# Kernel tuning notes

Measured on AMD Instinct MI355X. Metric: run time of the kernel, lower is better.

Reference implementation:

```python
"""Hybrid decoder trunk, DEPTH layers, causal everywhere.
Even layers: pre-RMSNorm -> ONE combined input projection whose columns are split between
  (A) multi-scale retention heads (chunkwise recurrent form, RetNet) and
  (B) dilated sliding-window attention heads (LongNet mixture of (window, dilation) patterns),
  outputs concatenated -> ONE output projection -> residual.
Odd layers: pre-RMSNorm -> (C) sliding-window GQA with learned attention sinks -> residual.
Every layer: pre-RMSNorm -> squared-ReLU MLP -> residual.
Inputs: x (BATCH, SEQ, D_MODEL) float32, positions (BATCH, SEQ) int32, per-layer weights.
Output: (BATCH, SEQ, D_MODEL).
"""
import math
import jax, jax.numpy as jnp
from jax import lax
import numpy as np


D_MODEL = 1024
BATCH = 4
SEQ = 4096
DEPTH = 2

HEAD_DIM = 64
BLOCK = 128
EPS = 1e-6
RET_HEADS = 4
RET_QK_DIM = 64
RET_V_DIM = 128
RET_CHUNK = 128
RET_THETA = 10000.0
DIL_HEADS = 8
DIL_PATTERNS = ((128, 1), (512, 4), (2048, 16))
SWA_Q_HEADS = 16
SWA_KV_HEADS = 4
SWA_WINDOW = 128
ROPE_THETA = 500000.0
ROPE_DIMS = HEAD_DIM // 4
D_FF = 4 * D_MODEL
EVEN_SPLITS = (RET_HEADS * RET_QK_DIM, RET_HEADS * RET_QK_DIM, RET_HEADS * RET_V_DIM, RET_HEADS * RET_V_DIM,
               DIL_HEADS * HEAD_DIM, DIL_HEADS * HEAD_DIM, DIL_HEADS * HEAD_DIM)
EVEN_IN = sum(EVEN_SPLITS)
EVEN_MIX = RET_HEADS * RET_V_DIM + DIL_HEADS * HEAD_DIM
SWA_SPLITS = (SWA_Q_HEADS * HEAD_DIM, SWA_KV_HEADS * HEAD_DIM, SWA_KV_HEADS * HEAD_DIM)
SWA_IN = sum(SWA_SPLITS)
SWA_MIX = SWA_Q_HEADS * HEAD_DIM


def rmsnorm(x, g):
    xf = x.astype(jnp.float32)
    y = xf * lax.rsqrt(jnp.mean(xf * xf, axis=-1, keepdims=True) + EPS)
    return (y * g.astype(jnp.float32)).astype(x.dtype)


def to_heads(t, n_heads):
    b, s, _ = t.shape
    return t.reshape(b, s, n_heads, -1).transpose(0, 2, 1, 3)


def from_heads(t):
    b, h, s, d = t.shape
    return t.transpose(0, 2, 1, 3).reshape(b, s, h * d)


def rope(x, pos, n_rot, theta):
    half = n_rot // 2
    inv = jnp.power(jnp.float32(theta), -jnp.arange(half, dtype=jnp.float32) * (2.0 / n_rot))
    ang = pos.astype(jnp.float32)[:, None, :, None] * inv
    cos, sin = jnp.cos(ang), jnp.sin(ang)
    xf = x.astype(jnp.float32)
    x1, x2, rest = xf[..., :half], xf[..., half:n_rot], xf[..., n_rot:]
    return jnp.concatenate([x1 * cos - x2 * sin, x2 * cos + x1 * sin, rest], axis=-1)


def banded_attn(q, k, v, max_dist, sinks=None):
    '''Causal banded softmax attention: query t sees keys at distance 0..max_dist.
    q: (B,Hk,G,L,d); k, v: (B,Hk,L,d); sinks: optional (Hk,G) logits added to the denominator.
    Returns output (B,Hk,G,L,d) float32 and log-denominator (B,Hk,G,L).'''
    b, hk, g, L, d = q.shape
    bs = math.gcd(L, BLOCK)
    nb = L // bs
    P = max_dist
    kp = jnp.pad(k.astype(jnp.float32), ((0, 0), (0, 0), (P, 0), (0, 0)))
    vp = jnp.pad(v.astype(jnp.float32), ((0, 0), (0, 0), (P, 0), (0, 0)))
    idx = (jnp.arange(nb) * bs)[:, None] + jnp.arange(bs + P)[None, :]
    kb = kp[:, :, idx]
    vb = vp[:, :, idx]
    qb = q.astype(jnp.float32).reshape(b, hk, g, nb, bs, d)
    s = jnp.einsum('bhgnqd,bhnkd->bhgnqk', qb, kb) * (d ** -0.5)
    qpos = jnp.arange(L).reshape(nb, bs)
    kpos = idx - P
    dist = qpos[:, :, None] - kpos[:, None, :]
    valid = (dist >= 0) & (dist <= max_dist) & (kpos[:, None, :] >= 0)
    s = jnp.where(valid, s, -jnp.inf)
    m = jnp.max(s, axis=-1, keepdims=True)
    if sinks is not None:
        sk = sinks.astype(jnp.float32).reshape(1, hk, g, 1, 1, 1)
        m = jnp.maximum(m, sk)
    p = jnp.exp(s - m)
    den = jnp.sum(p, axis=-1, keepdims=True)
    if sinks is not None:
        den = den + jnp.exp(sk - m)
    o = jnp.einsum('bhgnqk,bhnkd->bhgnqd', p, vb) / den
    lse = (m + jnp.log(den))[..., 0]
    return o.reshape(b, hk, g, L, d), lse.reshape(b, hk, g, L)


def dilated_attention(q, k, v):
    '''LongNet-style mixture of dilated causal sliding windows. q,k,v: (B,H,S,d) float32.
    For (w, r): keys at distances 0, r, 2r, ..., w, gathered by stride (residue classes mod r).
    Pattern outputs combined with weights proportional to their softmax denominators.'''
    b, h, S, d = q.shape
    outs, lses = [], []
    for w, r in DIL_PATTERNS:
        L = S // r
        def split(t):
            return t.reshape(b, h, L, r, d).transpose(0, 1, 3, 2, 4).reshape(b, h * r, L, d)
        o, lse = banded_attn(split(q)[:, :, None], split(k), split(v), w // r)
        outs.append(o[:, :, 0].reshape(b, h, r, L, d).transpose(0, 1, 3, 2, 4).reshape(b, h, S, d))
        lses.append(lse[:, :, 0].reshape(b, h, r, L).transpose(0, 1, 3, 2).reshape(b, h, S))
    wts = jax.nn.softmax(jnp.stack(lses, axis=0), axis=0)
    return jnp.sum(wts[..., None] * jnp.stack(outs, axis=0), axis=0)


def retention(q, k, v):
    '''Chunkwise-recurrent multi-scale retention. q,k: (B,H,S,dk) float32 (rotated, k pre-scaled),
    v: (B,H,S,dv). out_t = sum_{s<=t} gamma_h^(t-s) (q_t . k_s) v_s.'''
    b, h, S, dk = q.shape
    dv = v.shape[-1]
    C = math.gcd(S, RET_CHUNK)
    nc = S // C
    log_gamma = jnp.log1p(-jnp.exp2(-5.0 - jnp.arange(h, dtype=jnp.float32)))
    qc = q.reshape(b, h, nc, C, dk)
    kc = k.reshape(b, h, nc, C, dk)
    vc = v.astype(jnp.float32).reshape(b, h, nc, C, dv)
    i = jnp.arange(C, dtype=jnp.float32)
    diff = i[:, None] - i[None, :]
    decay = jnp.where(diff >= 0, jnp.exp(log_gamma[:, None, None] * jnp.maximum(diff, 0.0)), 0.0)
    scores = jnp.einsum('bhncd,bhnkd->bhnck', qc, kc) * decay[None, :, None]
    o_inner = jnp.einsum('bhnck,bhnkv->bhncv', scores, vc)
    xi = jnp.exp(log_gamma[:, None] * (i + 1.0))
    zeta = jnp.exp(log_gamma[:, None] * (C - 1.0 - i))
    chunk_decay = jnp.exp(log_gamma * C)
    kz = kc * zeta[None, :, None, :, None]

    def step(R, inp):
        q_n, kz_n, v_n = inp
        o = jnp.einsum('bhcd,bhdv->bhcv', q_n, R)
        R = R * chunk_decay[None, :, None, None] + jnp.einsum('bhcd,bhcv->bhdv', kz_n, v_n)
        return R, o

    R0 = jnp.zeros((b, h, dk, dv), jnp.float32)
    _, o_cross = lax.scan(step, R0, (qc.transpose(2, 0, 1, 3, 4), kz.transpose(2, 0, 1, 3, 4),
                                     vc.transpose(2, 0, 1, 3, 4)))
    o_cross = o_cross.transpose(1, 2, 0, 3, 4) * xi[None, :, None, :, None]
    return (o_inner + o_cross).reshape(b, h, S, dv)


def even_mixer(h, positions, w_in, w_out, gn_gain, q_gain, k_gain):
    proj = h @ w_in
    cuts = [int(c) for c in np.cumsum(EVEN_SPLITS)[:-1]]
    rq, rk, rv, rg, dq, dk, dv = jnp.split(proj, cuts, axis=-1)
    rq = rope(to_heads(rq, RET_HEADS), positions, RET_QK_DIM, RET_THETA)
    rk = rope(to_heads(rk, RET_HEADS), positions, RET_QK_DIM, RET_THETA) * (RET_QK_DIM ** -0.5)
    ro = retention(rq, rk, to_heads(rv, RET_HEADS))
    mu = jnp.mean(ro, axis=-1, keepdims=True)
    var = jnp.mean(jnp.square(ro - mu), axis=-1, keepdims=True)
    ro = (ro - mu) * lax.rsqrt(var + EPS) * gn_gain.astype(jnp.float32)[None, :, None, :]
    ra = jax.nn.silu(rg.astype(jnp.float32)) * from_heads(ro)
    dq = rope(rmsnorm(to_heads(dq, DIL_HEADS), q_gain), positions, ROPE_DIMS, ROPE_THETA)
    dk = rope(rmsnorm(to_heads(dk, DIL_HEADS), k_gain), positions, ROPE_DIMS, ROPE_THETA)
    da = from_heads(dilated_attention(dq, dk, to_heads(dv, DIL_HEADS).astype(jnp.float32)))
    mixed = jnp.concatenate([ra, da], axis=-1).astype(h.dtype)
    return mixed @ w_out


def swa_mixer(h, positions, w_qkv, b_qkv, w_out, q_gain, k_gain, sinks):
    b, S, _ = h.shape
    g = SWA_Q_HEADS // SWA_KV_HEADS
    proj = h @ w_qkv + b_qkv
    cuts = [int(c) for c in np.cumsum(SWA_SPLITS)[:-1]]
    q, k, v = jnp.split(proj, cuts, axis=-1)
    q = rope(rmsnorm(to_heads(q, SWA_Q_HEADS), q_gain), positions, ROPE_DIMS, ROPE_THETA)
    k = rope(rmsnorm(to_heads(k, SWA_KV_HEADS), k_gain), positions, ROPE_DIMS, ROPE_THETA)
    v = to_heads(v, SWA_KV_HEADS)
    q = q.reshape(b, SWA_KV_HEADS, g, S, HEAD_DIM)
    o, _ = banded_attn(q, k, v, SWA_WINDOW - 1, sinks.reshape(SWA_KV_HEADS, g))
    o = o.reshape(b, SWA_Q_HEADS, S, HEAD_DIM)
    return from_heads(o).astype(h.dtype) @ w_out


def sq_relu_mlp(h, w_up, w_down):
    return jnp.square(jax.nn.relu(h @ w_up)) @ w_down


def setup_inputs(seed: int = 0) -> dict:
    key = jax.random.key(seed)
    ks = jax.random.split(key, 20)
    ne, no = (DEPTH + 1) // 2, DEPTH // 2
    f32 = jnp.float32

    def w(k, shape, fan_in):
        return jax.random.normal(k, shape, f32) * (fan_in ** -0.5)

    def gain(k, shape):
        return 1.0 + 0.05 * jax.random.normal(k, shape, f32)

    return {
        'x': jax.random.normal(ks[0], (BATCH, SEQ, D_MODEL), f32),
        'positions': jnp.broadcast_to(jnp.arange(SEQ, dtype=jnp.int32), (BATCH, SEQ)),
        'norm_mix': gain(ks[1], (DEPTH, D_MODEL)),
        'norm_mlp': gain(ks[2], (DEPTH, D_MODEL)),
        'mlp_w_up': w(ks[3], (DEPTH, D_MODEL, D_FF), D_MODEL),
        'mlp_w_down': w(ks[4], (DEPTH, D_FF, D_MODEL), D_FF),
        'hyb_w_in': w(ks[5], (ne, D_MODEL, EVEN_IN), D_MODEL),
        'hyb_w_out': w(ks[6], (ne, EVEN_MIX, D_MODEL), EVEN_MIX),
        'ret_gn_gain': gain(ks[7], (ne, RET_HEADS, RET_V_DIM)),
        'dil_q_gain': gain(ks[8], (ne, HEAD_DIM)),
        'dil_k_gain': gain(ks[9], (ne, HEAD_DIM)),
        'swa_w_qkv': w(ks[10], (no, D_MODEL, SWA_IN), D_MODEL),
        'swa_b_qkv': 0.02 * jax.random.normal(ks[11], (no, SWA_IN), f32),
        'swa_w_out': w(ks[12], (no, SWA_MIX, D_MODEL), SWA_MIX),
        'swa_q_gain': gain(ks[13], (no, HEAD_DIM)),
        'swa_k_gain': gain(ks[14], (no, HEAD_DIM)),
        'swa_sinks': 0.5 * jax.random.normal(ks[15], (no, SWA_Q_HEADS), f32),
    }


def reference(x, positions, norm_mix, norm_mlp, mlp_w_up, mlp_w_down, hyb_w_in, hyb_w_out,
              ret_gn_gain, dil_q_gain, dil_k_gain, swa_w_qkv, swa_b_qkv, swa_w_out,
              swa_q_gain, swa_k_gain, swa_sinks):
    for layer in range(DEPTH):
        i = layer // 2
        h = rmsnorm(x, norm_mix[layer])
        if layer % 2 == 0:
            x = x + even_mixer(h, positions, hyb_w_in[i], hyb_w_out[i], ret_gn_gain[i],
                               dil_q_gain[i], dil_k_gain[i])
        else:
            x = x + swa_mixer(h, positions, swa_w_qkv[i], swa_b_qkv[i], swa_w_out[i],
                              swa_q_gain[i], swa_k_gain[i], swa_sinks[i])
        h = rmsnorm(x, norm_mlp[layer])
        x = x + sq_relu_mlp(h, mlp_w_up[layer], mlp_w_down[layer])
    return x
```

## Files before the change

kernel.hip:

```cpp
#include <hip/hip_runtime.h>
#include <hip/hip_cooperative_groups.h>
#include <cstdio>
#include <cstdint>
namespace cg = cooperative_groups;
namespace pg8 {
#define PG8_LAS __attribute__((address_space(3)))
typedef unsigned short bf16_t;
typedef short bf16x8 __attribute__((ext_vector_type(8)));
typedef float f32x4 __attribute__((ext_vector_type(4)));
typedef unsigned u32x4 __attribute__((ext_vector_type(4)));
constexpr int BM = 256, BK = 64, HALF = 128, HTB = HALF * BK * 2  , STAGE_BYTES = 8 * HTB, NXCD = 8, WGM = 8;

__host__ __device__ __forceinline__ int lds_byte(int r, int c) { const int st = (r >> 4) * 2 + (c >> 5), rr = r & 15, cc = c & 31, ob = rr * 64 + cc * 2; return st * 1024 + (ob ^ (((ob >> 9) & 1) << 5)); }
__host__ __device__ __forceinline__ void stage_rc(int b, int& R, int& C) { const int st = b / 1024, sb = b % 1024, swz = sb ^ (((sb >> 9) & 1) << 5); R = (st >> 1) * 16 + swz / 64; C = (st & 1) * 32 + (swz % 64) / 2; }
__host__ __device__ __forceinline__ int perm32(int rho) { const int n = rho >> 4, i = rho & 15; return 8 * (i >> 2) + 4 * n + (i & 3); }

struct Unit { int pm, pn; };
struct Gemm { const bf16_t* A; const bf16_t* Bt; int M, N, K; };

struct StaticOrder {
    int nM, nN, nwg, G, c;
    __host__ __device__ void init(int M, int N, int G_, int c_) { nM = M / BM; nN = N / BM; nwg = nM * nN; G = G_; c = c_; }
    __host__ __device__ bool next(int i, Unit& u) const {
        const long L = (long)i * G + c; if (L >= nwg) return false;
// ... 134 lines not shown
#endif
#define GAS __attribute__((address_space(1)))
#define LAS __attribute__((address_space(3)))
#define DI __device__ __forceinline__
typedef unsigned short bf16;
typedef unsigned v4u __attribute__((ext_vector_type(4)));
typedef unsigned v2u __attribute__((ext_vector_type(2)));
typedef float f32x4 __attribute__((ext_vector_type(4)));
typedef float f32x16 __attribute__((ext_vector_type(16)));
typedef short bf16x8 __attribute__((ext_vector_type(8)));
typedef short s16x4 __attribute__((ext_vector_type(4)));
#define MFMA32(a, b, c) __builtin_amdgcn_mfma_f32_32x32x16_bf16((a), (b), (c), 0, 0, 0)

constexpr int NWAVES = 8, NTHR = 512;
constexpr int BATCH = 4, SEQ = 4096, D = 1024, M = BATCH * SEQ, FF = 4096;
constexpr int NIN = 3072, NQKV = 1536, NRET = 1536;
constexpr float EPS = 1e-6f;
constexpr float LOG2E = 1.4426950408889634f, LN2 = 0.6931471805599453f;
constexpr float QSCALE = 0.125f * LOG2E;

constexpr size_t MiB = 1u << 20;
constexpr size_t WS_BAR = 512 * 1024, WS_GRP = WS_BAR + 16384, WS_BAR_BYTES = 32768, WS_XID = WS_BAR + 32768;
constexpr size_t WS_SS = 0;
constexpr size_t WS_WIN = 1 * MiB, WS_WOUT = 7 * MiB, WS_UP0 = 9 * MiB, WS_UP1 = 17 * MiB, WS_DN0 = 25 * MiB, WS_DN1 = 33 * MiB, WS_QKV = 41 * MiB, WS_SWO = 44 * MiB;
constexpr size_t WS_ROPER = 46 * MiB, WS_ROPED = 50 * MiB, WS_LSE = 51 * MiB;
constexpr size_t WS_XA = 53 * MiB;
constexpr size_t WS_PROJ = 85 * MiB;
constexpr size_t WS_DIL = 133 * MiB;
constexpr size_t WS_XB = 85 * MiB;
constexpr size_t WS_HID = 117 * MiB;
constexpr size_t WS_AO = WS_XA;
constexpr size_t WS_OP = 181 * MiB;
constexpr size_t WS_SB = 229 * MiB;
constexpr size_t WS_END = 245 * MiB;
constexpr int LDS_BYTES = 147456;

DI unsigned pk2(float lo, float hi) { return pg8::cvt_pk_bf16(lo, hi); }
DI float bf_lo(unsigned u) { return __uint_as_float(u << 16); }
DI float bf_hi(unsigned u) { return __uint_as_float(u & 0xffff0000u); }
DI int crow(int i, int h) { return (i & 3) + 8 * (i >> 2) + 4 * h; }
DI bf16x8 pack8(const f32x16& x, int s) {
    v4u p; p.x = pk2(x[8 * s], x[8 * s + 1]); p.y = pk2(x[8 * s + 2], x[8 * s + 3]); p.z = pk2(x[8 * s + 4], x[8 * s + 5]); p.w = pk2(x[8 * s + 6], x[8 * s + 7]);
    return __builtin_bit_cast(bf16x8, p);
// ... 31 lines not shown
                for (int bj = 0; bj < 2; ++bj) {
                    f32x4 v0 = acc[ai][bj][m][0] * s + bv[bj][0], v1 = acc[ai][bj][m][1] * s + bv[bj][1];
                    if (ACT == 1) {
#pragma unroll
                        for (int e = 0; e < 4; ++e) { const float a = fmaxf(v0[e], 0.f), b = fmaxf(v1[e], 0.f); v0[e] = a * a; v1[e] = b * b; }
                    }
                    v4u w; w.x = pk2(v0[0], v0[1]); w.y = pk2(v0[2], v0[3]); w.z = pk2(v1[0], v1[1]); w.w = pk2(v1[2], v1[3]);
                    *(v4u*)(rowp + bj * 128) = w;
                }
            }
    }
};

template <int LAYER> struct EpiProj {
    static constexpr bool PERM = true, AFTER_DRAIN = false;
    bf16* O; const float* ss; const float* bias; const float* ropeR; const float* ropeD; const float* qg; const float* kg; bf16* Odil;
    __device__ __forceinline__ void operator()(const pg8::f32x4 (&acc)[2][2][4][2], const pg8::Unit& u, int wr, int wc, int fr, int fq) const {
        constexpr int LDC = LAYER == 0 ? NIN : NQKV;
        const int slot = 4 * u.pn + wc;
        int type = 0; float sc = 1.0f; const float* gain = qg;
        if (LAYER == 0) { if (slot < 8) { type = 1; sc = slot >= 4 ? 0.125f : 1.0f; } else if (slot >= 24 && slot < 40) { type = 2; if (slot < 32) sc = QSCALE; else gain = kg; } }
        else { if (slot < 20) { type = 2; if (slot < 16) sc = QSCALE; else gain = kg; } }
        const int row0 = u.pm * 256 + wr * 64 + fr, d0 = 8 * fq;
        f32x4 bv[2][2], gv[2][2];
#pragma unroll
        for (int bj = 0; bj < 2; ++bj)
#pragma unroll
            for (int n = 0; n < 2; ++n) {
                bv[bj][n] = (LAYER == 1) ? *(const f32x4*)(bias + 64 * slot + 32 * bj + d0 + 4 * n) : (f32x4){0.f, 0.f, 0.f, 0.f};
                gv[bj][n] = (type == 2) ? *(const f32x4*)(gain + 32 * bj + d0 + 4 * n) : (f32x4){1.f, 1.f, 1.f, 1.f};
            }
// ... 43 lines not shown
#pragma unroll
                    for (int n = 0; n < 2; ++n) {
                        const f32x4 c4 = cc[mm][n], s4 = sn[mm][n];
#pragma unroll
                        for (int e = 0; e < 4; ++e) {
                            const float own = v[0][n][e], other = __shfl_xor(own, 16);
                            const float rot = (fq == 0) ? (own * c4[e] - other * s4[e]) : (own * c4[e] + other * s4[e]);
                            v[0][n][e] = (fq < 2) ? rot : own;
                        }
                    }
#pragma unroll
                    for (int bj = 0; bj < 2; ++bj)
#pragma unroll
                        for (int n = 0; n < 2; ++n) v[bj][n] = v[bj][n] * sc;
                }
                bf16* rowp;
                if (LAYER == 0) {
                    if (slot < 24) rowp = O + (size_t)row * NRET + 64 * slot + d0;
                    else { const int which = (slot - 24) >> 3, hh = (slot - 24) & 7;
                           rowp = Odil + ((((size_t)which * BATCH + (row >> 12)) * 8 + hh) * SEQ + (row & (SEQ - 1))) * 64 + d0; }
                } else rowp = O + (size_t)row * LDC + 64 * slot + d0;
#pragma unroll
                for (int bj = 0; bj < 2; ++bj) {
                    v4u w; w.x = pk2(v[bj][0][0], v[bj][0][1]); w.y = pk2(v[bj][0][2], v[bj][0][3]); w.z = pk2(v[bj][1][0], v[bj][1][1]); w.w = pk2(v[bj][1][2], v[bj][1][3]);
                    *(v4u*)(rowp + 32 * bj) = w;
                }
            }
        }
    }
};
template <bool BASEB, bool WF32, bool LAST> struct EpiResid {
    static constexpr bool PERM = true, AFTER_DRAIN = false;
    const float* base; const bf16* baseb; float* out; bf16* xb; float* ss; int dry; int pmsh;
    const unsigned* wcnt; unsigned wtarget;
    __device__ __forceinline__ void operator()(const pg8::f32x4 (&acc)[2][2][4][2], const pg8::Unit& u, int wr, int wc, int fr, int fq) const {
        const int row0 = (u.pm >> pmsh) * 256 + wr * 64 + fr, col0 = u.pn * 256 + wc * 32 + 8 * fq;
// ... 162 lines not shown
        const int m = it / 24, slot = it % 24;
        if (slot < 8) ret_rope(proj + (size_t)m * NIN + 64 * slot, dry ? junk + (size_t)it * 64 : proj + (size_t)m * NIN + 64 * slot, ropeR + (size_t)m * 64, slot >= 4 ? 0.125f : 1.0f);
        else norm_rope(proj + (size_t)m * NIN + 1024 + 64 * slot, dry ? junk + (size_t)it * 64 : proj + (size_t)m * NIN + 1024 + 64 * slot, ropeD + (size_t)m * 16, slot < 16 ? P.dq_gain : P.dk_gain, slot < 16 ? QSCALE : 1.0f);
    }
}
DI void post1(const Ptrs& P, bool dry) {
    bf16* junk = (bf16*)(P.ws + WS_OP);
    bf16* proj = (bf16*)(P.ws + WS_PROJ); const float* ropeD = (const float*)(P.ws + WS_ROPED);
    const int gt = blockIdx.x * NTHR + threadIdx.x, NGT = gridDim.x * NTHR;
    for (int it = gt; it < M * 20; it += NGT) {
        const int m = it / 20, slot = it % 20;
        norm_rope(proj + (size_t)m * NQKV + 64 * slot, dry ? junk + (size_t)it * 64 : proj + (size_t)m * NQKV + 64 * slot, ropeD + (size_t)m * 16, slot < 16 ? P.sq_gain : P.sk_gain, slot < 16 ? QSCALE : 1.0f);
    }
}

template <bool STRICT0, bool SINK>
DI void banded_wave(const bf16x8 (&qf)[4], const LAS unsigned char* kb, unsigned vaddr, unsigned vh, int jlo, float sinkv, int n, int hl, f32x16 (&o)[2], float& m_out, float& den_out) {
    f32x16 st[5];
#pragma unroll
    for (int j = 0; j < 5; ++j) {
        f32x16 c;
#pragma unroll
        for (int i = 0; i < 16; ++i) c[i] = 0.f;
#pragma unroll
        for (int s = 0; s < 4; ++s) { const bf16x8 a = *(const LAS bf16x8*)(kb + (32 * j + n) * 144 + (16 * s + 8 * hl) * 2); c = MFMA32(a, qf[s], c); }
        st[j] = c;
    }
    const float NINF = -__builtin_inff();
    float mx = NINF;
#pragma unroll
// ... 28 lines not shown
            s16x4 a0l, a0h, a1l, a1h;
            const unsigned ad = vaddr + (32 * j + 16 * s2) * 64;
            TR4(a0l, a0h, a1l, a1h, ad, ad + vh);
            o[0] = MFMA32(cat4(a0l, a0h), pf, o[0]); o[1] = MFMA32(cat4(a1l, a1h), pf, o[1]);
        }
    m_out = mx; den_out = den;
}

struct DilU { int p, b, h, sh, res, qb; };
DI DilU dil_decode(int u) { DilU d; d.p = u % 3; const int rem = u / 3; d.b = rem >> 7; d.h = (rem >> 4) & 7; const int idx16 = rem & 15; d.sh = 2 * d.p; d.res = idx16 & ((1 << d.sh) - 1); d.qb = idx16 >> d.sh; return d; }
DI void dil_issue(const DilU& d, const bf16* proj, int tid, int wave, int lane, v4u (&kreg)[6], v4u (&vreg)[6], bf16x8 (&qf)[4]) {
    const int l0 = 256 * d.qb; const size_t tokbase = (size_t)d.b * SEQ;
#pragma unroll
    for (int c = 0; c < 6; ++c) {
        const int id = tid + 512 * c, row = id >> 3, ch = id & 7, l = l0 - 128 + row;
        if (l >= 0) { const bf16* src = proj + ((size_t)(d.b * 8 + d.h) * SEQ + ((size_t)l << d.sh) + d.res) * 64 + ch * 8;
            kreg[c] = *(const v4u*)(src + (size_t)1 * BATCH * 8 * SEQ * 64); vreg[c] = *(const v4u*)(src + (size_t)2 * BATCH * 8 * SEQ * 64); }
        else { kreg[c] = (v4u){0u, 0u, 0u, 0u}; vreg[c] = (v4u){0u, 0u, 0u, 0u}; }
    }
    const int ql = l0 + 32 * wave + (lane & 31);
    const bf16* qs = proj + ((size_t)(d.b * 8 + d.h) * SEQ + ((size_t)ql << d.sh) + d.res) * 64 + 8 * (lane >> 5);
#pragma unroll
    for (int s = 0; s < 4; ++s) qf[s] = *(const bf16x8*)(qs + 16 * s);
}
DI void dil_phase(const Ptrs& P, LAS unsigned char* lds, int tid, int wave, int lane) {
    const bf16* proj = (const bf16*)(P.ws + WS_DIL);
    bf16* op = (bf16*)(P.ws + WS_OP); float* lse = (float*)(P.ws + WS_LSE);
    constexpr unsigned KOFF = 0, VOFF = 384 * 144, VH = 384 * 64;
    int u = blockIdx.x; if (u >= 1536) return;
    const int n = lane & 31, hl = lane >> 5;
    const int i16 = lane & 15, q4 = i16 >> 2, p4 = i16 & 3, g16 = (lane >> 4) & 1;
    const unsigned vaddr = lds_addr(lds + VOFF) + (32 * wave + 4 * hl + q4) * 64 + (16 * g16 + 4 * p4) * 2;
    v4u kreg[6], vreg[6]; bf16x8 qn[4];
    DilU d = dil_decode(u);
    dil_issue(d, proj, tid, wave, lane, kreg, vreg, qn);
    for (;;) {
#pragma unroll
        for (int c = 0; c < 6; ++c) {
            const int id = tid + 512 * c, row = id >> 3, ch = id & 7;
            *(LAS v4u*)(lds + KOFF + row * 144 + ch * 16) = kreg[c];
            *(LAS v4u*)(lds + VOFF + (ch >> 2) * VH + row * 64 + (ch & 3) * 16) = vreg[c];
        }
        bf16x8 qf[4];
#pragma unroll
        for (int s = 0; s < 4; ++s) qf[s] = qn[s];
        __syncthreads();
        const int un = u + gridDim.x; const bool more = un < 1536;
        const DilU dn = dil_decode(more ? un : u);
        if (more) dil_issue(dn, proj, tid, wave, lane, kreg, vreg, qn);
        const int jlo = (d.qb == 0) ? max(0, 4 - wave) : 0;
        f32x16 o[2]; float mx, den;
        banded_wave<false, false>(qf, lds + KOFF + (32 * wave) * 144, vaddr, VH, jlo, 0.f, n, hl, o, mx, den);
        const float inv = 1.0f / den;
        const size_t qtok = (size_t)d.b * SEQ + ((size_t)(256 * d.qb + 32 * wave + n) << d.sh) + d.res;
        bf16* dst = op + ((size_t)d.p * M + qtok) * 512 + d.h * 64 + 4 * hl;
#pragma unroll
        for (int mt = 0; mt < 2; ++mt)
#pragma unroll
            for (int g = 0; g < 4; ++g) { v2u w; w.x = pk2(o[mt][4 * g] * inv, o[mt][4 * g + 1] * inv); w.y = pk2(o[mt][4 * g + 2] * inv, o[mt][4 * g + 3] * inv);
                *(v2u*)(dst + 32 * mt + 8 * g) = w; }
        if (hl == 0) lse[((size_t)d.p * M + qtok) * 8 + d.h] = (mx + __builtin_amdgcn_logf(den)) * LN2;
        __syncthreads();
        if (!more) break;
        u = un; d = dn;
    }
}

DI void swa_issue(int u, const bf16* proj, int tid, int wave, int lane, v4u (&kreg)[3], v4u (&vreg)[3], bf16x8 (&qf)[4]) {
    const int b = u >> 8, kvh = (u >> 6) & 3, qblk = u & 63, q0 = 64 * qblk;
    const size_t tokbase = (size_t)b * SEQ;
#pragma unroll
    for (int c = 0; c < 3; ++c) {
        const int id = tid + 512 * c, row = id >> 3, ch = id & 7, t = q0 - 128 + row;
        if (t >= 0) { const bf16* src = proj + (tokbase + t) * NQKV + kvh * 64 + ch * 8;
            kreg[c] = *(const v4u*)(src + 1024); vreg[c] = *(const v4u*)(src + 1280); }
        else { kreg[c] = (v4u){0u, 0u, 0u, 0u}; vreg[c] = (v4u){0u, 0u, 0u, 0u}; }
    }
// ... 10 lines not shown
    const int n = lane & 31, hl = lane >> 5, g = wave >> 1, qh = wave & 1;
    const int i16 = lane & 15, q4 = i16 >> 2, p4 = i16 & 3, g16 = (lane >> 4) & 1;
    const unsigned vaddr = lds_addr(lds + VOFF) + (32 * qh + 4 * hl + q4) * 64 + (16 * g16 + 4 * p4) * 2;
    v4u kreg[3], vreg[3]; bf16x8 qn[4];
    swa_issue(u, proj, tid, wave, lane, kreg, vreg, qn);
    for (;;) {
#pragma unroll
        for (int c = 0; c < 3; ++c) {
            const int id = tid + 512 * c, row = id >> 3, ch = id & 7;
            *(LAS v4u*)(lds + KOFF + row * 144 + ch * 16) = kreg[c];
            *(LAS v4u*)(lds + VOFF + (ch >> 2) * VH + row * 64 + (ch & 3) * 16) = vreg[c];
        }
        bf16x8 qf[4];
#pragma unroll
        for (int s = 0; s < 4; ++s) qf[s] = qn[s];
        __syncthreads();
        const int un = u + ustep; --left; const bool more = left > 0;
        if (more) swa_issue(un, proj, tid, wave, lane, kreg, vreg, qn);
        const int b = u >> 8, kvh = (u >> 6) & 3, qblk = u & 63, q0 = 64 * qblk, qhead = kvh * 4 + g;
        const int jlo = max(0, 4 - 2 * qblk - qh);
        const float sinkv = P.sinks[qhead] * LOG2E;
        f32x16 o[2]; float mx, den;
        banded_wave<true, true>(qf, lds + KOFF + (32 * qh) * 144, vaddr, VH, jlo, sinkv, n, hl, o, mx, den);
        const float inv = 1.0f / den;
        const size_t qtok = (size_t)b * SEQ + q0 + 32 * qh + n;
        bf16* dst = ao + (qtok >> 8) * 524288 + (qtok & 255) * D + qhead * 64 + 4 * hl;
#pragma unroll
        for (int mt = 0; mt < 2; ++mt)
#pragma unroll
            for (int gg = 0; gg < 4; ++gg) { v2u w; w.x = pk2(o[mt][4 * gg] * inv, o[mt][4 * gg + 1] * inv); w.y = pk2(o[mt][4 * gg + 2] * inv, o[mt][4 * gg + 3] * inv);
                *(v2u*)(dst + 32 * mt + 8 * gg) = w; }
        __syncthreads();
        if (!more) break;
        u = un;
    }
}

DI float ret_lg2(int h) { return __builtin_amdgcn_logf(1.0f - __builtin_amdgcn_exp2f(-5.0f - (float)h)); }
DI void retA_unit(int u, const Ptrs& P, LAS unsigned char* lds, int tid, int wave, int lane) {
    const bf16* proj = (const bf16*)(P.ws + WS_PROJ);
    bf16* sb = (bf16*)(P.ws + WS_SB) + (size_t)u * 8192;
    const int b = u >> 7, h = (u >> 5) & 3, nck = u & 31;
    const float lg2 = ret_lg2(h);
    const size_t tok0 = (size_t)b * SEQ + nck * 128;
    constexpr unsigned VOFF = 0, KOFF = 32768;
    v4u vreg[4], kreg[2];
#pragma unroll
    for (int c = 0; c < 4; ++c) { const int id = tid + 512 * c, row = id >> 4, ch = id & 15; vreg[c] = *(const v4u*)(proj + (tok0 + row) * NRET + 512 + h * 128 + ch * 8); }
#pragma unroll
    for (int c = 0; c < 2; ++c) { const int id = tid + 512 * c, row = id >> 3, ch = id & 7; kreg[c] = *(const v4u*)(proj + (tok0 + row) * NRET + 256 + h * 64 + ch * 8); }
#pragma unroll
    for (int c = 0; c < 4; ++c) { const int id = tid + 512 * c, row = id >> 4, ch = id & 15; *(LAS v4u*)(lds + VOFF + (ch >> 2) * 8192 + row * 64 + (ch & 3) * 16) = vreg[c]; }
#pragma unroll
    for (int c = 0; c < 2; ++c) { const int id = tid + 512 * c, row = id >> 3, ch = id & 7;
        const float z = __builtin_amdgcn_exp2f((float)(127 - row) * lg2);
        v4u k = kreg[c], w;
        w.x = pk2(bf_lo(k.x) * z, bf_hi(k.x) * z); w.y = pk2(bf_lo(k.y) * z, bf_hi(k.y) * z); w.z = pk2(bf_lo(k.z) * z, bf_hi(k.z) * z); w.w = pk2(bf_lo(k.w) * z, bf_hi(k.w) * z);
        *(LAS v4u*)(lds + KOFF + (ch >> 2) * 8192 + row * 64 + (ch & 3) * 16) = w; }
    __syncthreads();
    const int n = lane & 31, hl = lane >> 5, mt = wave >> 1, nt = wave & 1;
    const int i16 = lane & 15, q4 = i16 >> 2, p4 = i16 & 3, g16 = (lane >> 4) & 1;
    const unsigned lo = (8 * hl + q4) * 64 + (16 * g16 + 4 * p4) * 2;
    const unsigned va = lds_addr(lds + VOFF) + mt * 8192 + lo, ka = lds_addr(lds + KOFF) + nt * 8192 + lo;
    f32x16 acc;
#pragma unroll
    for (int i = 0; i < 16; ++i) acc[i] = 0.f;
#pragma unroll
    for (int s = 0; s < 8; ++s) {
        s16x4 al, ah, bl, bh;
        TR4N(al, ah, bl, bh, va + s * 1024, ka + s * 1024);
        acc = MFMA32(cat4(al, ah), cat4(bl, bh), acc);
    }
#pragma unroll
    for (int i = 0; i < 16; ++i) sb[(32 * mt + crow(i, hl)) * 64 + 32 * nt + n] = (bf16)(pk2(acc[i], 0.f) & 0xffffu);
    __syncthreads();
}

DI void retB_unit(int u, const Ptrs& P, LAS unsigned char* lds, int tid, int wave, int lane, float (&R)[2][8], bool have, bool carry) {
    const bf16* proj = (const bf16*)(P.ws + WS_PROJ);
    bf16* mixed = (bf16*)P.out;
    const int b = u >> 7, h = (u >> 5) & 3, nck = u & 31;
    const float lg2 = ret_lg2(h);
    const size_t tok0 = (size_t)b * SEQ + nck * 128;
    constexpr unsigned KOFF = 0, VOFF = 18432, ROFF = 51200;
    v4u vreg[4], kreg[2];
#pragma unroll
    for (int c = 0; c < 4; ++c) { const int id = tid + 512 * c, row = id >> 4, ch = id & 15; vreg[c] = *(const v4u*)(proj + (tok0 + row) * NRET + 512 + h * 128 + ch * 8); }
#pragma unroll
    for (int c = 0; c < 2; ++c) { const int id = tid + 512 * c, row = id >> 3, ch = id & 7; kreg[c] = *(const v4u*)(proj + (tok0 + row) * NRET + 256 + h * 64 + ch * 8); }
    const int n = lane & 31, hl = lane >> 5, qg = wave >> 1, dvh = wave & 1;
    bf16x8 qf[4];
    { const bf16* qs = proj + (tok0 + 32 * qg + n) * NRET + h * 64 + 8 * hl;
#pragma unroll
      for (int s = 0; s < 4; ++s) qf[s] = *(const bf16x8*)(qs + 16 * s); }
    v4u gate[4];
    { const bf16* gp = proj + (tok0 + (tid >> 2)) * NRET + 1024 + h * 128 + 32 * (tid & 3);
#pragma unroll
      for (int k8 = 0; k8 < 4; ++k8) gate[k8] = ((const v4u*)gp)[k8]; }
    const float cd = __builtin_amdgcn_exp2f(128.0f * lg2);
    v4u own[2];
    if (carry) { const v4u* so = (const v4u*)((const bf16*)(P.ws + WS_SB) + (size_t)u * 8192) + tid; own[0] = so[0]; own[1] = so[512]; }
    if (!have) {
#pragma unroll
        for (int j = 0; j < 2; ++j)
#pragma unroll
            for (int e = 0; e < 8; ++e) R[j][e] = 0.f;
        const v4u* sp = (const v4u*)((const bf16*)(P.ws + WS_SB) + (size_t)(u - nck) * 8192) + tid;
        for (int m0 = 0; m0 < nck; m0 += 8) {
            v4u t[8][2];
#pragma unroll
            for (int q = 0; q < 8; ++q) { const int mm = min(m0 + q, nck - 1);
// ... 9 lines not shown
    }
#pragma unroll
    for (int j = 0; j < 2; ++j) { const int e = (tid + 512 * j) * 8, dv = e >> 6, dk = e & 63;
        v4u w; w.x = pk2(R[j][0], R[j][1]); w.y = pk2(R[j][2], R[j][3]); w.z = pk2(R[j][4], R[j][5]); w.w = pk2(R[j][6], R[j][7]);
        *(LAS v4u*)(lds + ROFF + dv * 144 + dk * 2) = w; }
    if (carry) {
#pragma unroll
        for (int j = 0; j < 2; ++j) { const v4u x = own[j];
            R[j][0] = R[j][0] * cd + bf_lo(x.x); R[j][1] = R[j][1] * cd + bf_hi(x.x); R[j][2] = R[j][2] * cd + bf_lo(x.y); R[j][3] = R[j][3] * cd + bf_hi(x.y);
            R[j][4] = R[j][4] * cd + bf_lo(x.z); R[j][5] = R[j][5] * cd + bf_hi(x.z); R[j][6] = R[j][6] * cd + bf_lo(x.w); R[j][7] = R[j][7] * cd + bf_hi(x.w); }
    }
#pragma unroll
    for (int c = 0; c < 4; ++c) { const int id = tid + 512 * c, row = id >> 4, ch = id & 15; *(LAS v4u*)(lds + VOFF + (ch >> 2) * 8192 + row * 64 + (ch & 3) * 16) = vreg[c]; }
#pragma unroll
    for (int c = 0; c < 2; ++c) { const int id = tid + 512 * c, row = id >> 3, ch = id & 7; *(LAS v4u*)(lds + KOFF + row * 144 + ch * 16) = kreg[c]; }
    __syncthreads();
    f32x16 o[2];
#pragma unroll
    for (int mt = 0; mt < 2; ++mt) {
        f32x16 c;
#pragma unroll
        for (int i = 0; i < 16; ++i) c[i] = 0.f;
#pragma unroll
        for (int s = 0; s < 4; ++s) { const bf16x8 a = *(const LAS bf16x8*)(lds + ROFF + (64 * dvh + 32 * mt + n) * 144 + (16 * s + 8 * hl) * 2); c = MFMA32(a, qf[s], c); }
        const float xi = __builtin_amdgcn_exp2f((float)(32 * qg + n + 1) * lg2);
#pragma unroll
        for (int i = 0; i < 16; ++i) c[i] *= xi;
        o[mt] = c;
    }
    const int i16 = lane & 15, q4 = i16 >> 2, p4 = i16 & 3, g16 = (lane >> 4) & 1;
    const unsigned vaddr = lds_addr(lds + VOFF) + (2 * dvh) * 8192 + (4 * hl + q4) * 64 + (16 * g16 + 4 * p4) * 2;
// ... 2 lines not shown
#pragma unroll
        for (int i = 0; i < 16; ++i) st[i] = 0.f;
#pragma unroll
        for (int s = 0; s < 4; ++s) { const bf16x8 a = *(const LAS bf16x8*)(lds + KOFF + (32 * j + n) * 144 + (16 * s + 8 * hl) * 2); st = MFMA32(a, qf[s], st); }
#pragma unroll
        for (int i = 0; i < 16; ++i) { const int diff = 32 * (qg - j) + n - crow(i, hl); st[i] = diff >= 0 ? st[i] * __builtin_amdgcn_exp2f((float)diff * lg2) : 0.f; }
#pragma unroll
        for (int s2 = 0; s2 < 2; ++s2) {
            const bf16x8 pf = pack8(st, s2);
            s16x4 a0l, a0h, a1l, a1h;
            const unsigned ad = vaddr + (32 * j + 16 * s2) * 64;
            TR4(a0l, a0h, a1l, a1h, ad, ad + 8192);
            o[0] = MFMA32(cat4(a0l, a0h), pf, o[0]); o[1] = MFMA32(cat4(a1l, a1h), pf, o[1]);
        }
    }
    __syncthreads();
    LAS float* ot = (LAS float*)lds;
#pragma unroll
    for (int mt = 0; mt < 2; ++mt)
#pragma unroll
        for (int i = 0; i < 16; ++i) ot[(32 * qg + n) * 129 + 64 * dvh + 32 * mt + crow(i, hl)] = o[mt][i];
    __syncthreads();
    {
        const int c = tid >> 2, sg = tid & 3;
        float v[32]; float s = 0.f;
#pragma unroll
        for (int k = 0; k < 32; ++k) { v[k] = ot[c * 129 + 32 * sg + k]; s += v[k]; }
        s += __shfl_xor(s, 1); s += __shfl_xor(s, 2);
        const float mu = s * (1.0f / 128.0f);
        float q = 0.f;
#pragma unroll
        for (int k = 0; k < 32; ++k) { v[k] -= mu; q += v[k] * v[k]; }
        q += __shfl_xor(q, 1); q += __shfl_xor(q, 2);
        const float rs = 1.0f / sqrtf(q * (1.0f / 128.0f) + EPS);
        f32x4 gnv[8];
#pragma unroll
        for (int k4 = 0; k4 < 8; ++k4) gnv[k4] = *(const f32x4*)(P.gn_gain + h * 128 + 32 * sg + 4 * k4);
        bf16* dst = mixed + ((tok0 + c) >> 8) * 524288 + ((tok0 + c) & 255) * D + h * 128 + 32 * sg;
#pragma unroll
        for (int k8 = 0; k8 < 4; ++k8) {
            const v4u gu = gate[k8];
            float g[8] = {bf_lo(gu.x), bf_hi(gu.x), bf_lo(gu.y), bf_hi(gu.y), bf_lo(gu.z), bf_hi(gu.z), bf_lo(gu.w), bf_hi(gu.w)};
            float r[8];
#pragma unroll
            for (int e = 0; e < 8; ++e) { const float gate = g[e] / (1.0f + __expf(-g[e])); r[e] = v[8 * k8 + e] * rs * gnv[2 * k8 + (e >> 2)][e & 3] * gate; }
            v4u w; w.x = pk2(r[0], r[1]); w.y = pk2(r[2], r[3]); w.z = pk2(r[4], r[5]); w.w = pk2(r[6], r[7]);
            ((v4u*)dst)[k8] = w;
        }
    }
    __syncthreads();
}
DI void dil_combine(const Ptrs& P, int tokb, int nitems, int gt, int NGT) {
    const bf16* op = (const bf16*)(P.ws + WS_OP); const float* lse = (const float*)(P.ws + WS_LSE); bf16* mixed = (bf16*)P.out;
    for (int it = gt; it < nitems; it += NGT) {
        const int tok = tokb + (it >> 6), hh = (it >> 3) & 7, ch = it & 7;
        const float l0 = lse[((size_t)0 * M + tok) * 8 + hh], l1 = lse[((size_t)1 * M + tok) * 8 + hh], l2 = lse[((size_t)2 * M + tok) * 8 + hh];
        const float mx = fmaxf(l0, fmaxf(l1, l2));
        float w0 = __expf(l0 - mx), w1 = __expf(l1 - mx), w2 = __expf(l2 - mx);
        const float inv = 1.0f / (w0 + w1 + w2); w0 *= inv; w1 *= inv; w2 *= inv;
        const v4u a = *(const v4u*)(op + ((size_t)0 * M + tok) * 512 + hh * 64 + ch * 8);
        const v4u bb = *(const v4u*)(op + ((size_t)1 * M + tok) * 512 + hh * 64 + ch * 8);
        const v4u c = *(const v4u*)(op + ((size_t)2 * M + tok) * 512 + hh * 64 + ch * 8);
        v4u w;
        w.x = pk2(w0 * bf_lo(a.x) + w1 * bf_lo(bb.x) + w2 * bf_lo(c.x), w0 * bf_hi(a.x) + w1 * bf_hi(bb.x) + w2 * bf_hi(c.x));
        w.y = pk2(w0 * bf_lo(a.y) + w1 * bf_lo(bb.y) + w2 * bf_lo(c.y), w0 * bf_hi(a.y) + w1 * bf_hi(bb.y) + w2 * bf_hi(c.y));
// ... 126 lines not shown
    __syncthreads();
    XcdBarrier bar; bar.bar = (unsigned*)(ws + WS_BAR); bar.x = 0; bar.st = MISC + 8;
    if (hi - lo > 1) bar = xcd_barrier_post((unsigned*)(ws + WS_BAR), MISC + 8);
    if (tid == 0) __hip_atomic_store((unsigned*)(ws + WS_XID) + blockIdx.x, xb_xcc_id() + 1u, __ATOMIC_RELAXED, __HIP_MEMORY_SCOPE_AGENT);
#define IN(k) (lo <= (k) && (k) < hi)
#define SEAM(k) do { if (IN(k) && IN((k) + 1)) { for (int sr_ = 0; sr_ < srep; ++sr_) xcd_barrier(bar); } } while (0)
#if SYNC_REP != 1
    const int srep = args.sync_rep;
#else
    constexpr int srep = 1;
#endif

    if (IN(0)) { p0_prologue(P, lds, wave, lane); __syncthreads(); }
    SEAM(0);
    if (IN(1)) {
        EpiProj<0> E{(bf16*)(ws + WS_PROJ), ss, nullptr, (const float*)(ws + WS_ROPER), (const float*)(ws + WS_ROPED), P.dq_gain, P.dk_gain, (bf16*)(ws + WS_DIL)};
        run_gemm(lds, (const bf16*)(ws + WS_XA), (const bf16*)(ws + WS_WIN), NIN, D, E);
    }
    SEAM(1);
    if (IN(2)) {
        dil_phase(P, lds, tid, wave, lane);
        for (int u = blockIdx.x; u < 512; u += gridDim.x) retA_unit(u, P, lds, tid, wave, lane);
    }
    SEAM(2);
    const int gxcd = blockIdx.x & 7, gq = blockIdx.x >> 3, gslot = gq >> 2, grp_id = gxcd + 8 * gslot, mi = gq & 3;
    unsigned* gcnt = (unsigned*)(ws + WS_GRP) + 64 * grp_id;
    bool same_xcd = false;
    if (lo <= 0 && hi >= 4) {
        const unsigned* xid = (const unsigned*)(ws + WS_XID) + gxcd + 32 * gslot;
        const unsigned i0 = __hip_atomic_load(xid, __ATOMIC_RELAXED, __HIP_MEMORY_SCOPE_AGENT), i1 = __hip_atomic_load(xid + 8, __ATOMIC_RELAXED, __HIP_MEMORY_SCOPE_AGENT);
        const unsigned i2 = __hip_atomic_load(xid + 16, __ATOMIC_RELAXED, __HIP_MEMORY_SCOPE_AGENT), i3 = __hip_atomic_load(xid + 24, __ATOMIC_RELAXED, __HIP_MEMORY_SCOPE_AGENT);
// ... 7 lines not shown
          dil_combine(P, 256 * grp_id, 256 * 64, mi * NTHR + tid, 4 * NTHR); }
        group_sync(gcnt, 4u, same_xcd);
        unsigned* rdone = (unsigned*)(ws + WS_BAR) + 3584;
        if (tid == 0) (void)xb_add(rdone, 1u);
        { EpiResid<true, false, false> E{nullptr, (const bf16*)(ws + WS_XA), nullptr, (bf16*)(ws + WS_XB), ss + M, dryv, 1, rdone, gridDim.x}; GroupOrder S{2 * grp_id, mi, 1, 1};
          run_gemm_g(lds, (const bf16*)P.out, (const bf16*)(ws + WS_WOUT), D, D, S, E); }
        group_sync(gcnt, 8u, same_xcd);
        { EpiRowScale<1, false> E{(bf16*)(ws + WS_HID), FF, ss + M, nullptr}; GroupOrder S{grp_id, 4 * mi, 1, 4};
          run_gemm_g(lds, (const bf16*)(ws + WS_XB), (const bf16*)(ws + WS_UP0), FF, D, S, E); }
        group_sync(gcnt, 12u, same_xcd);
        { EpiResid<true, false, false> E{nullptr, (const bf16*)(ws + WS_XB), nullptr, (bf16*)(ws + WS_XA), ss + 2 * M, dryv, 0, nullptr, 0u}; GroupOrder S{grp_id, mi, 1, 1};
          run_gemm_g(lds, (const bf16*)(ws + WS_HID), (const bf16*)(ws + WS_DN0), D, FF, S, E); }
    }
    SEAM(3);
    if (IN(4)) {
        EpiProj<1> E{(bf16*)(ws + WS_PROJ), ss + 2 * M, P.b_qkv, nullptr, (const float*)(ws + WS_ROPED), P.sq_gain, P.sk_gain, nullptr};
        run_gemm(lds, (const bf16*)(ws + WS_XA), (const bf16*)(ws + WS_QKV), NQKV, D, E);
        if (gridDim.x == 256 && blockIdx.x >= 128) { __syncthreads(); p0_late(P, lds, wave, lane, 128); }
        else if (gridDim.x != 256) { __syncthreads(); p0_late(P, lds, wave, lane, 0); }
    }
    SEAM(4);
    if (IN(5)) {
        unsigned char* hidg = (grp_id < 56) ? ws + (size_t)(133 + 2 * grp_id) * MiB : ws + (size_t)(1 + 2 * (grp_id - 56)) * MiB;
        bf16* hid0 = (bf16*)hidg - (size_t)grp_id * 256 * FF;
        swa_phase(P, lds, tid, wave, lane, (grp_id >> 4) * 256 + mi * 64 + 4 * (grp_id & 15), 1, 4);
        group_sync(gcnt, 16u, same_xcd);
        { EpiResid<true, false, false> E{nullptr, (const bf16*)(ws + WS_XA), nullptr, (bf16*)(ws + WS_XA), ss + 3 * M, dryv, 1, nullptr, 0u}; GroupOrder S{2 * grp_id, mi, 1, 1};
          run_gemm_g(lds, (const bf16*)P.out, (const bf16*)(ws + WS_SWO), D, D, S, E); }
        group_sync(gcnt, 20u, same_xcd);
        { EpiRowScale<1, false> E{hid0, FF, ss + 3 * M, nullptr}; GroupOrder S{grp_id, 4 * mi, 1, 4};
          run_gemm_g(lds, (const bf16*)(ws + WS_XA), (const bf16*)(ws + WS_UP1), FF, D, S, E); }
// ... 45 lines not shown
```

Baseline: 860.1 us.

## Store layer-0 projection row-major and use lightweight LDS-only barriers

The layer-0 input-projection epilogue no longer scatters the dilated-attention Q/K/V into a separate per-(pattern, batch, head) layout. It writes the full projection row-major with stride NIN, and the dilated and retention phases now index that buffer directly. This removes the scattered epilogue writes and one workspace region, but the dilated K/V/Q gathers become strided row reads across a wide row. Several __syncthreads are also replaced by an LDS-counter wait plus s_barrier, which avoids waiting on outstanding global loads and stores at those points.

New measurement: 853.6 us. Within noise of the previous version (-0.8%).

```diff
diff --git a/kernel.hip b/kernel.hip
--- a/kernel.hip
+++ b/kernel.hip
@@ -172,7 +172,7 @@
 
 constexpr int NWAVES = 8, NTHR = 512;
 constexpr int BATCH = 4, SEQ = 4096, D = 1024, M = BATCH * SEQ, FF = 4096;
-constexpr int NIN = 3072, NQKV = 1536, NRET = 1536;
+constexpr int NIN = 3072, NQKV = 1536;
 constexpr float EPS = 1e-6f;
 constexpr float LOG2E = 1.4426950408889634f, LN2 = 0.6931471805599453f;
 constexpr float QSCALE = 0.125f * LOG2E;
@@ -184,7 +184,6 @@
 constexpr size_t WS_ROPER = 46 * MiB, WS_ROPED = 50 * MiB, WS_LSE = 51 * MiB;
 constexpr size_t WS_XA = 53 * MiB;
 constexpr size_t WS_PROJ = 85 * MiB;
-constexpr size_t WS_DIL = 133 * MiB;
 constexpr size_t WS_XB = 85 * MiB;
 constexpr size_t WS_HID = 117 * MiB;
 constexpr size_t WS_AO = WS_XA;
@@ -246,7 +245,7 @@
 
 template <int LAYER> struct EpiProj {
     static constexpr bool PERM = true, AFTER_DRAIN = false;
-    bf16* O; const float* ss; const float* bias; const float* ropeR; const float* ropeD; const float* qg; const float* kg; bf16* Odil;
+    bf16* O; const float* ss; const float* bias; const float* ropeR; const float* ropeD; const float* qg; const float* kg;
     __device__ __forceinline__ void operator()(const pg8::f32x4 (&acc)[2][2][4][2], const pg8::Unit& u, int wr, int wc, int fr, int fq) const {
         constexpr int LDC = LAYER == 0 ? NIN : NQKV;
         const int slot = 4 * u.pn + wc;
@@ -320,12 +319,7 @@
 #pragma unroll
                         for (int n = 0; n < 2; ++n) v[bj][n] = v[bj][n] * sc;
                 }
-                bf16* rowp;
-                if (LAYER == 0) {
-                    if (slot < 24) rowp = O + (size_t)row * NRET + 64 * slot + d0;
-                    else { const int which = (slot - 24) >> 3, hh = (slot - 24) & 7;
-                           rowp = Odil + ((((size_t)which * BATCH + (row >> 12)) * 8 + hh) * SEQ + (row & (SEQ - 1))) * 64 + d0; }
-                } else rowp = O + (size_t)row * LDC + 64 * slot + d0;
+                bf16* rowp = O + (size_t)row * LDC + 64 * slot + d0;
 #pragma unroll
                 for (int bj = 0; bj < 2; ++bj) {
                     v4u w; w.x = pk2(v[bj][0][0], v[bj][0][1]); w.y = pk2(v[bj][0][2], v[bj][0][3]); w.z = pk2(v[bj][1][0], v[bj][1][1]); w.w = pk2(v[bj][1][2], v[bj][1][3]);
@@ -518,6 +512,8 @@
     }
 }
 
+DI void lds_barrier() { asm volatile("s_waitcnt lgkmcnt(0)" ::: "memory"); __builtin_amdgcn_s_barrier(); asm volatile("" ::: "memory"); }
+
 template <bool STRICT0, bool SINK>
 DI void banded_wave(const bf16x8 (&qf)[4], const LAS unsigned char* kb, unsigned vaddr, unsigned vh, int jlo, float sinkv, int n, int hl, f32x16 (&o)[2], float& m_out, float& den_out) {
     f32x16 st[5];
@@ -576,17 +572,17 @@
 #pragma unroll
     for (int c = 0; c < 6; ++c) {
         const int id = tid + 512 * c, row = id >> 3, ch = id & 7, l = l0 - 128 + row;
-        if (l >= 0) { const bf16* src = proj + ((size_t)(d.b * 8 + d.h) * SEQ + ((size_t)l << d.sh) + d.res) * 64 + ch * 8;
-            kreg[c] = *(const v4u*)(src + (size_t)1 * BATCH * 8 * SEQ * 64); vreg[c] = *(const v4u*)(src + (size_t)2 * BATCH * 8 * SEQ * 64); }
+        if (l >= 0) { const bf16* src = proj + (tokbase + ((size_t)l << d.sh) + d.res) * NIN + d.h * 64 + ch * 8;
+            kreg[c] = *(const v4u*)(src + 2048); vreg[c] = *(const v4u*)(src + 2560); }
         else { kreg[c] = (v4u){0u, 0u, 0u, 0u}; vreg[c] = (v4u){0u, 0u, 0u, 0u}; }
     }
     const int ql = l0 + 32 * wave + (lane & 31);
-    const bf16* qs = proj + ((size_t)(d.b * 8 + d.h) * SEQ + ((size_t)ql << d.sh) + d.res) * 64 + 8 * (lane >> 5);
+    const bf16* qs = proj + (tokbase + ((size_t)ql << d.sh) + d.res) * NIN + 1536 + d.h * 64 + 8 * (lane >> 5);
 #pragma unroll
     for (int s = 0; s < 4; ++s) qf[s] = *(const bf16x8*)(qs + 16 * s);
 }
 DI void dil_phase(const Ptrs& P, LAS unsigned char* lds, int tid, int wave, int lane) {
-    const bf16* proj = (const bf16*)(P.ws + WS_DIL);
+    const bf16* proj = (const bf16*)(P.ws + WS_PROJ);
     bf16* op = (bf16*)(P.ws + WS_OP); float* lse = (float*)(P.ws + WS_LSE);
     constexpr unsigned KOFF = 0, VOFF = 384 * 144, VH = 384 * 64;
     int u = blockIdx.x; if (u >= 1536) return;
@@ -606,7 +602,7 @@
         bf16x8 qf[4];
 #pragma unroll
         for (int s = 0; s < 4; ++s) qf[s] = qn[s];
-        __syncthreads();
+        lds_barrier();
         const int un = u + gridDim.x; const bool more = un < 1536;
         const DilU dn = dil_decode(more ? un : u);
         if (more) dil_issue(dn, proj, tid, wave, lane, kreg, vreg, qn);
@@ -622,7 +618,7 @@
             for (int g = 0; g < 4; ++g) { v2u w; w.x = pk2(o[mt][4 * g] * inv, o[mt][4 * g + 1] * inv); w.y = pk2(o[mt][4 * g + 2] * inv, o[mt][4 * g + 3] * inv);
                 *(v2u*)(dst + 32 * mt + 8 * g) = w; }
         if (hl == 0) lse[((size_t)d.p * M + qtok) * 8 + d.h] = (mx + __builtin_amdgcn_logf(den)) * LN2;
-        __syncthreads();
+        lds_barrier();
         if (!more) break;
         u = un; d = dn;
     }
@@ -663,7 +659,7 @@
         bf16x8 qf[4];
 #pragma unroll
         for (int s = 0; s < 4; ++s) qf[s] = qn[s];
-        __syncthreads();
+        lds_barrier();
         const int un = u + ustep; --left; const bool more = left > 0;
         if (more) swa_issue(un, proj, tid, wave, lane, kreg, vreg, qn);
         const int b = u >> 8, kvh = (u >> 6) & 3, qblk = u & 63, q0 = 64 * qblk, qhead = kvh * 4 + g;
@@ -679,7 +675,7 @@
 #pragma unroll
             for (int gg = 0; gg < 4; ++gg) { v2u w; w.x = pk2(o[mt][4 * gg] * inv, o[mt][4 * gg + 1] * inv); w.y = pk2(o[mt][4 * gg + 2] * inv, o[mt][4 * gg + 3] * inv);
                 *(v2u*)(dst + 32 * mt + 8 * gg) = w; }
-        __syncthreads();
+        lds_barrier();
         if (!more) break;
         u = un;
     }
@@ -695,9 +691,9 @@
     constexpr unsigned VOFF = 0, KOFF = 32768;
     v4u vreg[4], kreg[2];
 #pragma unroll
-    for (int c = 0; c < 4; ++c) { const int id = tid + 512 * c, row = id >> 4, ch = id & 15; vreg[c] = *(const v4u*)(proj + (tok0 + row) * NRET + 512 + h * 128 + ch * 8); }
-#pragma unroll
-    for (int c = 0; c < 2; ++c) { const int id = tid + 512 * c, row = id >> 3, ch = id & 7; kreg[c] = *(const v4u*)(proj + (tok0 + row) * NRET + 256 + h * 64 + ch * 8); }
+    for (int c = 0; c < 4; ++c) { const int id = tid + 512 * c, row = id >> 4, ch = id & 15; vreg[c] = *(const v4u*)(proj + (tok0 + row) * NIN + 512 + h * 128 + ch * 8); }
+#pragma unroll
+    for (int c = 0; c < 2; ++c) { const int id = tid + 512 * c, row = id >> 3, ch = id & 7; kreg[c] = *(const v4u*)(proj + (tok0 + row) * NIN + 256 + h * 64 + ch * 8); }
 #pragma unroll
     for (int c = 0; c < 4; ++c) { const int id = tid + 512 * c, row = id >> 4, ch = id & 15; *(LAS v4u*)(lds + VOFF + (ch >> 2) * 8192 + row * 64 + (ch & 3) * 16) = vreg[c]; }
 #pragma unroll
@@ -706,7 +702,7 @@
         v4u k = kreg[c], w;
         w.x = pk2(bf_lo(k.x) * z, bf_hi(k.x) * z); w.y = pk2(bf_lo(k.y) * z, bf_hi(k.y) * z); w.z = pk2(bf_lo(k.z) * z, bf_hi(k.z) * z); w.w = pk2(bf_lo(k.w) * z, bf_hi(k.w) * z);
         *(LAS v4u*)(lds + KOFF + (ch >> 2) * 8192 + row * 64 + (ch & 3) * 16) = w; }
-    __syncthreads();
+    lds_barrier();
     const int n = lane & 31, hl = lane >> 5, mt = wave >> 1, nt = wave & 1;
     const int i16 = lane & 15, q4 = i16 >> 2, p4 = i16 & 3, g16 = (lane >> 4) & 1;
     const unsigned lo = (8 * hl + q4) * 64 + (16 * g16 + 4 * p4) * 2;
@@ -722,7 +718,7 @@
     }
 #pragma unroll
     for (int i = 0; i < 16; ++i) sb[(32 * mt + crow(i, hl)) * 64 + 32 * nt + n] = (bf16)(pk2(acc[i], 0.f) & 0xffffu);
-    __syncthreads();
+    lds_barrier();
 }
 
 DI void retB_unit(int u, const Ptrs& P, LAS unsigned char* lds, int tid, int wave, int lane, float (&R)[2][8], bool have, bool carry) {
@@ -734,16 +730,16 @@
     constexpr unsigned KOFF = 0, VOFF = 18432, ROFF = 51200;
     v4u vreg[4], kreg[2];
 #pragma unroll
-    for (int c = 0; c < 4; ++c) { const int id = tid + 512 * c, row = id >> 4, ch = id & 15; vreg[c] = *(const v4u*)(proj + (tok0 + row) * NRET + 512 + h * 128 + ch * 8); }
-#pragma unroll
-    for (int c = 0; c < 2; ++c) { const int id = tid + 512 * c, row = id >> 3, ch = id & 7; kreg[c] = *(const v4u*)(proj + (tok0 + row) * NRET + 256 + h * 64 + ch * 8); }
+    for (int c = 0; c < 4; ++c) { const int id = tid + 512 * c, row = id >> 4, ch = id & 15; vreg[c] = *(const v4u*)(proj + (tok0 + row) * NIN + 512 + h * 128 + ch * 8); }
+#pragma unroll
+    for (int c = 0; c < 2; ++c) { const int id = tid + 512 * c, row = id >> 3, ch = id & 7; kreg[c] = *(const v4u*)(proj + (tok0 + row) * NIN + 256 + h * 64 + ch * 8); }
     const int n = lane & 31, hl = lane >> 5, qg = wave >> 1, dvh = wave & 1;
     bf16x8 qf[4];
-    { const bf16* qs = proj + (tok0 + 32 * qg + n) * NRET + h * 64 + 8 * hl;
+    { const bf16* qs = proj + (tok0 + 32 * qg + n) * NIN + h * 64 + 8 * hl;
 #pragma unroll
       for (int s = 0; s < 4; ++s) qf[s] = *(const bf16x8*)(qs + 16 * s); }
     v4u gate[4];
-    { const bf16* gp = proj + (tok0 + (tid >> 2)) * NRET + 1024 + h * 128 + 32 * (tid & 3);
+    { const bf16* gp = proj + (tok0 + (tid >> 2)) * NIN + 1024 + h * 128 + 32 * (tid & 3);
 #pragma unroll
       for (int k8 = 0; k8 < 4; ++k8) gate[k8] = ((const v4u*)gp)[k8]; }
     const float cd = __builtin_amdgcn_exp2f(128.0f * lg2);
@@ -783,7 +779,7 @@
     for (int c = 0; c < 4; ++c) { const int id = tid + 512 * c, row = id >> 4, ch = id & 15; *(LAS v4u*)(lds + VOFF + (ch >> 2) * 8192 + row * 64 + (ch & 3) * 16) = vreg[c]; }
 #pragma unroll
     for (int c = 0; c < 2; ++c) { const int id = tid + 512 * c, row = id >> 3, ch = id & 7; *(LAS v4u*)(lds + KOFF + row * 144 + ch * 16) = kreg[c]; }
-    __syncthreads();
+    lds_barrier();
     f32x16 o[2];
 #pragma unroll
     for (int mt = 0; mt < 2; ++mt) {
@@ -816,13 +812,13 @@
             o[0] = MFMA32(cat4(a0l, a0h), pf, o[0]); o[1] = MFMA32(cat4(a1l, a1h), pf, o[1]);
         }
     }
-    __syncthreads();
+    lds_barrier();
     LAS float* ot = (LAS float*)lds;
 #pragma unroll
     for (int mt = 0; mt < 2; ++mt)
 #pragma unroll
         for (int i = 0; i < 16; ++i) ot[(32 * qg + n) * 129 + 64 * dvh + 32 * mt + crow(i, hl)] = o[mt][i];
-    __syncthreads();
+    lds_barrier();
     {
         const int c = tid >> 2, sg = tid & 3;
         float v[32]; float s = 0.f;
@@ -850,7 +846,7 @@
             ((v4u*)dst)[k8] = w;
         }
     }
-    __syncthreads();
+    lds_barrier();
 }
 DI void dil_combine(const Ptrs& P, int tokb, int nitems, int gt, int NGT) {
     const bf16* op = (const bf16*)(P.ws + WS_OP); const float* lse = (const float*)(P.ws + WS_LSE); bf16* mixed = (bf16*)P.out;
@@ -1007,7 +1003,7 @@
     if (IN(0)) { p0_prologue(P, lds, wave, lane); __syncthreads(); }
     SEAM(0);
     if (IN(1)) {
-        EpiProj<0> E{(bf16*)(ws + WS_PROJ), ss, nullptr, (const float*)(ws + WS_ROPER), (const float*)(ws + WS_ROPED), P.dq_gain, P.dk_gain, (bf16*)(ws + WS_DIL)};
+        EpiProj<0> E{(bf16*)(ws + WS_PROJ), ss, nullptr, (const float*)(ws + WS_ROPER), (const float*)(ws + WS_ROPED), P.dq_gain, P.dk_gain};
         run_gemm(lds, (const bf16*)(ws + WS_XA), (const bf16*)(ws + WS_WIN), NIN, D, E);
     }
     SEAM(1);
@@ -1045,7 +1041,7 @@
     }
     SEAM(3);
     if (IN(4)) {
-        EpiProj<1> E{(bf16*)(ws + WS_PROJ), ss + 2 * M, P.b_qkv, nullptr, (const float*)(ws + WS_ROPED), P.sq_gain, P.sk_gain, nullptr};
+        EpiProj<1> E{(bf16*)(ws + WS_PROJ), ss + 2 * M, P.b_qkv, nullptr, (const float*)(ws + WS_ROPED), P.sq_gain, P.sk_gain};
         run_gemm(lds, (const bf16*)(ws + WS_XA), (const bf16*)(ws + WS_QKV), NQKV, D, E);
         if (gridDim.x == 256 && blockIdx.x >= 128) { __syncthreads(); p0_late(P, lds, wave, lane, 128); }
         else if (gridDim.x != 256) { __syncthreads(); p0_late(P, lds, wave, lane, 0); }
```
